# Performance work log

Measured on AMD Instinct MI355X. Metric: run time of the kernel, lower is better.

## Reference

```python
import jax, jax.numpy as jnp
from jax import lax
import numpy as np

D_MODEL = 1024
BATCH = 2
SEQ = 8192
DEPTH = 1
DEC_BATCH = 128
DEC_SEQ = 8
PAST_LEN = 2048
PAGE_SIZE = 128

H_FOX = 8
DH_FOX = 64
FOX_BLOCK = 128
FOX_BIAS_CENTER = 2.0
H_GLA = 4
DK_GLA = 64
DV_GLA = 128
GLA_GATE_RANK = 16
GLA_TAU = 16.0
GLA_CHUNK = 64
N_MEM = 256
H_MEM = 4
DH_MEM = D_MODEL // H_MEM
N_KEYS = 128
N_EXPERTS = N_KEYS * N_KEYS
H_PEER = 8
D_KEY = 256
PEER_TOPK = 16
PEER_BLOCK = 256

EPS = 1e-6
NEG_INF = -1e30
FOX_W = H_FOX * DH_FOX
GLA_KW = H_GLA * DK_GLA
GLA_VW = H_GLA * DV_GLA
MIX_W = FOX_W + GLA_VW
IN_SIZES = (FOX_W, FOX_W, FOX_W, H_FOX, GLA_KW, GLA_KW, GLA_VW, GLA_GATE_RANK, GLA_VW)
D_IN = sum(IN_SIZES)


def rmsnorm(x, g):
    xf = x.astype(jnp.float32)
    y = xf * lax.rsqrt(jnp.mean(xf * xf, axis=-1, keepdims=True) + EPS)
    return (y * g.astype(jnp.float32)).astype(x.dtype)


def mixer_inputs(h, w_in, b_fox_f, w_gla_gate2, b_gla_gate):
    B, L, _ = h.shape
    splits = [int(s) for s in np.cumsum(IN_SIZES)[:-1]]
    fq, fk, fv, ff, gq, gk, gv, gg, gr = jnp.split(h @ w_in, splits, axis=-1)
    fq = fq.reshape(B, L, H_FOX, DH_FOX)
    fk = fk.reshape(B, L, H_FOX, DH_FOX)
    fv = fv.reshape(B, L, H_FOX, DH_FOX)
    logf = jax.nn.log_sigmoid((ff + b_fox_f).astype(jnp.float32))
    gq = gq.reshape(B, L, H_GLA, DK_GLA) * (DK_GLA ** -0.5)
    gk = gk.reshape(B, L, H_GLA, DK_GLA)
    gv = gv.reshape(B, L, H_GLA, DV_GLA)
    z = (gg @ w_gla_gate2 + b_gla_gate).astype(jnp.float32)
    log_a = (jax.nn.log_sigmoid(z) / GLA_TAU).reshape(B, L, H_GLA, DK_GLA)
    return fq, fk, fv, logf, gq, gk, gv, log_a, gr


def fox_prompt(q, k, v, logf):
    B, L, H, Dh = q.shape
    scale = Dh ** -0.5
    c_t = jnp.cumsum(logf, axis=1).transpose(0, 2, 1)
    nb = L // FOX_BLOCK
    qb = q.reshape(B, nb, FOX_BLOCK, H, Dh).transpose(1, 0, 2, 3, 4)
    cb = c_t.reshape(B, H, nb, FOX_BLOCK).transpose(2, 0, 1, 3)
    starts = jnp.arange(nb, dtype=jnp.int32) * FOX_BLOCK
    k_pos = jnp.arange(L, dtype=jnp.int32)

    def block(args):
        qi, ci, s0 = args
        s = jnp.einsum('bqhd,bkhd->bhqk', qi, k).astype(jnp.float32) * scale
        s = s + ci[..., :, None] - c_t[:, :, None, :]
        q_pos = s0 + jnp.arange(FOX_BLOCK, dtype=jnp.int32)
        s = jnp.where(k_pos[None, :] <= q_pos[:, None], s, NEG_INF)
        p = jax.nn.softmax(s, axis=-1).astype(v.dtype)
        return jnp.einsum('bhqk,bkhd->bqhd', p, v)

    o = lax.map(block, (qb, cb, starts))
    return o.transpose(1, 0, 2, 3, 4).reshape(B, L, H * Dh)


def fox_sample(q, k, v, logf, k_past, v_past, logf_past):
    B, L, H, Dh = q.shape
    P = k_past.shape[1]
    scale = Dh ** -0.5
    c_past = jnp.cumsum(logf_past.astype(jnp.float32), axis=1).transpose(0, 2, 1)
    c_new = c_past[:, :, -1:] + jnp.cumsum(logf, axis=1).transpose(0, 2, 1)
    s_past = jnp.einsum('bqhd,bkhd->bhqk', q, k_past).astype(jnp.float32) * scale
    s_past = s_past + c_new[..., :, None] - c_past[:, :, None, :]
    s_new = jnp.einsum('bqhd,bkhd->bhqk', q, k).astype(jnp.float32) * scale
    s_new = s_new + c_new[..., :, None] - c_new[:, :, None, :]
    s_new = jnp.where(jnp.tril(jnp.ones((L, L), dtype=bool)), s_new, NEG_INF)
    p = jax.nn.softmax(jnp.concatenate([s_past, s_new], axis=-1), axis=-1).astype(v.dtype)
    o = jnp.einsum('bhqk,bkhd->bqhd', p[..., :P], v_past) + jnp.einsum('bhqk,bkhd->bqhd', p[..., P:], v)
    return o.reshape(B, L, H * Dh)


def gla_chunk_size(L):
    return GLA_CHUNK if L % GLA_CHUNK == 0 else L


def gla_chunked(q, k, v, log_a, s0, chunk):
    B, L, H, dk = q.shape
    dv = v.shape[-1]
    n = L // chunk

    def blk(t):
        return t.astype(jnp.float32).reshape(B, n, chunk, H, t.shape[-1]).transpose(0, 3, 1, 2, 4)

    q, k, v, la = blk(q), blk(k), blk(v), blk(log_a)
    b = jnp.cumsum(la, axis=3)
    b_last = b[:, :, :, -1:, :]
    q_dec = q * jnp.exp(b)
    att = jnp.einsum('bhncd,bhnsd->bhncs', q_dec, k * jnp.exp(-b))
    att = jnp.where(jnp.tril(jnp.ones((chunk, chunk), dtype=bool)), att, 0.0)
    o_intra = jnp.einsum('bhncs,bhnse->bhnce', att, v)
    chunk_kv = jnp.einsum('bhnsd,bhnse->nbhde', k * jnp.exp(b_last - b), v)
    decay = jnp.exp(b_last[:, :, :, 0, :]).transpose(2, 0, 1, 3)

    def step(S, inp):
        dec, kv = inp
        return dec[..., None] * S + kv, S

    s_final, s_prev = lax.scan(step, s0.astype(jnp.float32), (decay, chunk_kv))
    o_inter = jnp.einsum('bhncd,nbhde->bhnce', q_dec, s_prev)
    o = (o_intra + o_inter).transpose(0, 2, 3, 1, 4).reshape(B, L, H, dv)
    return o, s_final


def mix_out(fox_o, gla_o, gr, g_gla_out, w_out):
    B, L = fox_o.shape[:2]
    gla_n = rmsnorm(gla_o, g_gla_out.reshape(H_GLA, DV_GLA)).reshape(B, L, GLA_VW)
    gla_n = gla_n * jax.nn.silu(gr.astype(jnp.float32))
    merged = jnp.concatenate([fox_o, gla_n.astype(fox_o.dtype)], axis=-1)
    return merged @ w_out


def memory_kv(mem, g_mem, w_mem_k, w_mem_v):
    B, M, _ = mem.shape
    m = rmsnorm(mem, g_mem)
    return (m @ w_mem_k).reshape(B, M, H_MEM, DH_MEM), (m @ w_mem_v).reshape(B, M, H_MEM, DH_MEM)


def cross_attn(h, mk, mv, w_q, w_o):
    B, L, _ = h.shape
    q = (h @ w_q).reshape(B, L, H_MEM, DH_MEM)
    s = jnp.einsum('blhd,bmhd->bhlm', q, mk).astype(jnp.float32) * (DH_MEM ** -0.5)
    p = jax.nn.softmax(s, axis=-1).astype(mv.dtype)
    o = jnp.einsum('bhlm,bmhd->blhd', p, mv).reshape(B, L, H_MEM * DH_MEM)
    return o @ w_o


def peer_ffn(h, w_q, subkeys, u, v):
    shp = h.shape
    hf = h.reshape(-1, shp[-1])
    T = hf.shape[0]
    pad = (-T) % PEER_BLOCK
    hp = jnp.pad(hf, ((0, pad), (0, 0))).reshape(-1, PEER_BLOCK, shp[-1])

    def block(hb):
        q = (hb @ w_q).reshape(PEER_BLOCK, H_PEER, 2, D_KEY // 2)
        s1 = jnp.einsum('thd,kd->thk', q[:, :, 0], subkeys[0]).astype(jnp.float32)
        s2 = jnp.einsum('thd,kd->thk', q[:, :, 1], subkeys[1]).astype(jnp.float32)
        v1, i1 = lax.top_k(s1, PEER_TOPK)
        v2, i2 = lax.top_k(s2, PEER_TOPK)
        cand = (v1[..., :, None] + v2[..., None, :]).reshape(PEER_BLOCK, H_PEER, PEER_TOPK * PEER_TOPK)
        sc, ci = lax.top_k(cand, PEER_TOPK)
        e = (jnp.take_along_axis(i1, ci // PEER_TOPK, axis=-1) * N_KEYS
             + jnp.take_along_axis(i2, ci % PEER_TOPK, axis=-1))
        g = jax.nn.softmax(sc, axis=-1)
        a = jax.nn.gelu(jnp.einsum('thkd,td->thk', u[e], hb).astype(jnp.float32))
        w = (g * a).astype(hb.dtype)
        return jnp.einsum('thk,thkd->td', w, v[e])

    out = lax.map(block, hp).reshape(-1, shp[-1])[:T]
    return out.reshape(shp)


def setup_inputs(seed: int = 0) -> dict:
    key = jax.random.key(seed)
    ks = iter(jax.random.split(key, 32))

    def nrm(shape, scale):
        return jax.random.normal(next(ks), shape, jnp.float32) * scale

    def gain(shape):
        return 1.0 + nrm(shape, 0.02)

    n_pages = PAST_LEN // PAGE_SIZE
    n_pool = (DEC_BATCH * n_pages * 5) // 4
    x_prompt = nrm((BATCH, SEQ, D_MODEL), 1.0)
    x_sample = nrm((DEC_BATCH, DEC_SEQ, D_MODEL), 1.0)
    cache_fox_k = nrm((DEPTH, n_pool, PAGE_SIZE, H_FOX, DH_FOX), 1.0)
    cache_fox_v = nrm((DEPTH, n_pool, PAGE_SIZE, H_FOX, DH_FOX), 1.0)
    cache_fox_logf = jax.nn.log_sigmoid(FOX_BIAS_CENTER + nrm((DEPTH, n_pool, PAGE_SIZE, H_FOX), 1.0))
    state_gla = nrm((DEPTH, DEC_BATCH, H_GLA, DK_GLA, DV_GLA), 1.0)
    cache_mem_k = nrm((DEPTH, DEC_BATCH, N_MEM, H_MEM, DH_MEM), 1.0)
    cache_mem_v = nrm((DEPTH, DEC_BATCH, N_MEM, H_MEM, DH_MEM), 1.0)
    page_table = jax.random.permutation(next(ks), n_pool)[:DEC_BATCH * n_pages]
    page_table = page_table.reshape(DEC_BATCH, n_pages).astype(jnp.int32)
    mem_prompt = nrm((BATCH, N_MEM, D_MODEL), 1.0)
    return {
        'x_prompt': x_prompt,
        'x_sample': x_sample,
        'cache_fox_k': cache_fox_k,
        'cache_fox_v': cache_fox_v,
        'cache_fox_logf': cache_fox_logf,
        'state_gla': state_gla,
        'cache_mem_k': cache_mem_k,
        'cache_mem_v': cache_mem_v,
        'page_table': page_table,
        'mem_prompt': mem_prompt,
        'g_mix': gain((DEPTH, D_MODEL)),
        'w_in': nrm((DEPTH, D_MODEL, D_IN), D_MODEL ** -0.5),
        'b_fox_f': FOX_BIAS_CENTER + nrm((DEPTH, H_FOX), 0.1),
        'w_gla_gate2': nrm((DEPTH, GLA_GATE_RANK, GLA_KW), GLA_GATE_RANK ** -0.5),
        'b_gla_gate': nrm((DEPTH, GLA_KW), 0.1),
        'g_gla_out': gain((DEPTH, GLA_VW)),
        'w_out': nrm((DEPTH, MIX_W, D_MODEL), MIX_W ** -0.5),
        'g_cross': gain((DEPTH, D_MODEL)),
        'g_mem': gain((DEPTH, D_MODEL)),
        'w_mem_k': nrm((DEPTH, D_MODEL, H_MEM * DH_MEM), D_MODEL ** -0.5),
        'w_mem_v': nrm((DEPTH, D_MODEL, H_MEM * DH_MEM), D_MODEL ** -0.5),
        'w_cross_q': nrm((DEPTH, D_MODEL, H_MEM * DH_MEM), D_MODEL ** -0.5),
        'w_cross_o': nrm((DEPTH, H_MEM * DH_MEM, D_MODEL), D_MODEL ** -0.5),
        'g_ffn': gain((DEPTH, D_MODEL)),
        'peer_w_q': nrm((DEPTH, D_MODEL, H_PEER * D_KEY), D_MODEL ** -0.5),
        'peer_subkeys': nrm((DEPTH, 2, N_KEYS, D_KEY // 2), (D_KEY // 2) ** -0.5),
        'peer_u': nrm((DEPTH, N_EXPERTS, D_MODEL), D_MODEL ** -0.5),
        'peer_v': nrm((DEPTH, N_EXPERTS, D_MODEL), D_MODEL ** -0.5),
        'g_final': gain((D_MODEL,)),
    }


def reference(x_prompt, x_sample, cache_fox_k, cache_fox_v, cache_fox_logf, state_gla,
              cache_mem_k, cache_mem_v, page_table, mem_prompt, g_mix, w_in, b_fox_f,
              w_gla_gate2, b_gla_gate, g_gla_out, w_out, g_cross, g_mem, w_mem_k, w_mem_v,
              w_cross_q, w_cross_o, g_ffn, peer_w_q, peer_subkeys, peer_u, peer_v, g_final):
    xp, xs = x_prompt, x_sample
    Bp, Lp = xp.shape[:2]
    Bs, Ls = xs.shape[:2]
    fk_p, fv_p, fl_p, gs_p, mk_p, mv_p = [], [], [], [], [], []
    fk_s, fv_s, fl_s, gs_s = [], [], [], []
# ... rest of the reference not shown
```

## Files before the change

### kernel.hip

```cpp
#define PH_MAX 13
#include <hip/hip_runtime.h>
#include <cstdio>
#include <cstdint>

namespace pg8 {
#define PG8_LAS __attribute__((address_space(3)))
typedef unsigned short bf16_t;
typedef short bf16x8 __attribute__((ext_vector_type(8)));
typedef float f32x4 __attribute__((ext_vector_type(4)));
typedef unsigned u32x4 __attribute__((ext_vector_type(4)));
typedef unsigned u32x2 __attribute__((ext_vector_type(2)));
constexpr int BM = 256, BK = 64, HALF = 128, HTB = HALF * BK * 2  , STAGE_BYTES = 8 * HTB, NXCD = 8, WGM = 8;

__host__ __device__ __forceinline__ int lds_byte(int r, int c) { const int st = (r >> 4) * 2 + (c >> 5), rr = r & 15, cc = c & 31, ob = rr * 64 + cc * 2; return st * 1024 + (ob ^ (((ob >> 9) & 1) << 5)); }
__host__ __device__ __forceinline__ void stage_rc(int b, int& R, int& C) { const int st = b / 1024, sb = b % 1024, swz = sb ^ (((sb >> 9) & 1) << 5); R = (st >> 1) * 16 + swz / 64; C = (st & 1) * 32 + (swz % 64) / 2; }

struct Unit { int pm, pn; };
struct Gemm { const bf16_t* A; const bf16_t* Bt; int lda, ldb, K; };

struct StaticOrder {
    int nM, nN, nwg, G, c;
    __host__ __device__ void init(int M, int N, int G_, int c_) { nM = M / BM; nN = N / BM; nwg = nM * nN; G = G_; c = c_; }
    __host__ __device__ bool next(int i, Unit& u) const {
        const long L = (long)i * G + c; if (L >= nwg) return false;
// ... 534 lines not shown
    for (int t = F.tid >> 6; t < nt; t += 8) { float z = bb;
#pragma unroll
        for (int q = 0; q < 4; ++q) { const f32x4 g4 = *(const LAS f32x4*)(GGS + t * 16 + 4 * q); z += g4.x * wc[4 * q] + g4.y * wc[4 * q + 1] + g4.z * wc[4 * q + 2] + g4.w * wc[4 * q + 3]; }
        LA[t * 64 + dk] = log_sigmoid(z) * (1.f / 16.f); }
}
__device__ __forceinline__ void gla_cumsum64(const Frame& F, LAS float* LA, LAS float* SEG) {
    const int dk = F.lane, w = F.wave; float v[8]; float run = 0.f;
#pragma unroll
    for (int i = 0; i < 8; ++i) { run += LA[(8 * w + i) * 64 + dk]; v[i] = run; }
    SEG[w * 64 + dk] = run;
    __syncthreads();
    float pre = 0.f;
    for (int j = 0; j < w; ++j) pre += SEG[j * 64 + dk];
#pragma unroll
    for (int i = 0; i < 8; ++i) LA[(8 * w + i) * 64 + dk] = v[i] + pre;
    __syncthreads();
}
__device__ __forceinline__ void gla_g1_unit(const Frame& F, const Args& a, int u) {
    unsigned char* ws = a.ws;
    const int b = u >> 9, h = (u >> 7) & 3, n = u & 127; const int row0 = b * SEQ + n * 64;
    LAS float* LA = (LAS float*)F.lds; LAS float* KR = LA + 4096; LAS float* SEG = KR + 4096; LAS float* GGS = SEG + 512; LAS float* VS = GGS + 1024;
#pragma unroll
    for (int i = 0; i < 16; ++i) { const int e = F.tid + NTHR * i; VS[e] = ((const float*)(ws + WS_GV))[(size_t)(row0 + (e >> 7)) * 512 + h * 128 + (e & 127)]; }
    gla_gate_tile(F, (const float*)(ws + WS_GG), (const float*)a.in[I_WG2], (const float*)a.in[I_BG], row0, h, 64, LA, GGS);
    __syncthreads();
    gla_cumsum64(F, LA, SEG);
    if (F.tid < 64) ((float*)(ws + WS_GDEC))[(size_t)((b * 4 + h) * 128 + n) * 64 + F.tid] = __expf(LA[63 * 64 + F.tid]);
    const float* gk = (const float*)(ws + WS_GK); float* bbuf = (float*)(ws + WS_BB);
#pragma unroll
    for (int i = 0; i < 8; ++i) { const int e = F.tid + NTHR * i; const int t = e >> 6, dk = e & 63; const float bb = LA[e]; bbuf[(size_t)(row0 + t) * 256 + h * 64 + dk] = bb;
        KR[e] = gk[(size_t)(row0 + t) * 256 + h * 64 + dk] * __expf(LA[63 * 64 + dk] - bb); }
    __syncthreads();
    {
        const int dvq = F.tid & 31, dkq = F.tid >> 5; float acc[4][4];
#pragma unroll
        for (int i = 0; i < 4; ++i)
#pragma unroll
            for (int j = 0; j < 4; ++j) acc[i][j] = 0.f;
#pragma unroll 8
        for (int t = 0; t < 64; ++t) { const f32x4 v4 = *(const LAS f32x4*)(VS + t * 128 + 4 * dvq), k4 = *(const LAS f32x4*)(KR + t * 64 + 4 * dkq);
#pragma unroll
            for (int i = 0; i < 4; ++i)
#pragma unroll
                for (int j = 0; j < 4; ++j) acc[i][j] += k4[i] * v4[j]; }
        float* kv = (float*)(ws + WS_GKV) + ((size_t)((b * 4 + h) * 128 + n) * 64 + 4 * dkq) * 128 + 4 * dvq;
#pragma unroll
        for (int i = 0; i < 4; ++i) *(f32x4*)(kv + (size_t)i * 128) = (f32x4){acc[i][0], acc[i][1], acc[i][2], acc[i][3]};
    }
    __syncthreads();
}
__device__ __forceinline__ void gla_scan(const Frame& F, const Args& a) {
    int tid = F.wave * 64 + lane_id(); asm volatile("" : "+v"(tid));
    if (tid >= 256) return;
    for (int e = F.vcu * 256 + tid; e < 65536; e += F.G * 256) {
// ... 125 lines not shown
#define FOX_KB(t_, pos_) (-LOG2E * ((lcp[pos_] + __shfl(pbx, (t_) >> 2)) - cref))
    const int NT = (q0 + 256) / 64;
    int t0 = 0;
    {
        float kn = (lane < 32) ? FN[((b * 8 + h) * 32 + lane) * 2 + 1] : 0.f;
#pragma unroll
        for (int o = 1; o < 64; o <<= 1) kn = fmaxf(kn, __shfl_xor(kn, o));
        const float qk2 = 2.f * sqrtf(FN[((b * 8 + h) * 32 + qb) * 2]) * sqrtf(kn) * 1.01f;
        const int nbefore = q0 / 64;
        int found = -1;
        for (int base = 0; base < nbefore && found < 0; base += 64) {
            const int tl = nbefore - 1 - base - lane;
            const int tlc = tl < 0 ? 0 : tl; const float kbl = -LOG2E * ((lcp[tlc * 64 + 63] + __shfl(pbx, tlc >> 2)) - cref);
            const bool dead = (tl >= 0) && (qk2 + kbl < -FOX_SKIP);
            const unsigned long long bm = __ballot(dead);
            if (bm) found = nbefore - 1 - base - (int)__builtin_ctzll(bm);
        }
        t0 = found + 1;
        t0 = __builtin_amdgcn_readfirstlane(t0);
    }
    const int kkey = tid & 63, kch = tid >> 6, vkey = tid >> 3, vch = tid & 7;
    const bf16* ksrc = KF + (rowbase + kkey) * 512 + h * 64 + kch * 8;
    const bf16* vsrc = VF + (rowbase + vkey) * 512 + h * 64 + vch * 8;
    v4u kreg = *(const v4u*)(ksrc + (size_t)t0 * 64 * 512), vreg = *(const v4u*)(vsrc + (size_t)t0 * 64 * 512); float kbreg = FOX_KB(t0, t0 * 64 + (tid & 63));
    float m_run = -INFINITY, l_run = 0.f; f32x16 o0 = {}, o1 = {};
    const int qpos = q0 + wid * 32 + r32;
    const int vbase = (4 * hi + ((lane & 15) >> 2)) * 192 + (16 * ((lane >> 4) & 1) + 4 * (lane & 3)) * 2;
    for (int t = t0; t < NT; ++t) {
        __syncthreads();
        *(LAS v4u*)(Ks + kch * 1024 + kkey * 16) = kreg; *(LAS v4u*)(Vs + vkey * 192 + vch * 16) = vreg; if (tid < 64) KBs[tid] = kbreg;
        __syncthreads();
        if (t + 1 < NT) { kreg = *(const v4u*)(ksrc + (size_t)(t + 1) * 64 * 512); vreg = *(const v4u*)(vsrc + (size_t)(t + 1) * 64 * 512); kbreg = FOX_KB(t + 1, (t + 1) * 64 + (tid & 63)); }
        const int k0 = t * 64;
        if (k0 > q0 + wid * 32 + 31) continue;
        f32x16 p0 = {}, p1 = {};
#pragma unroll
        for (int d0 = 0; d0 < 4; ++d0) {
            const bf16x8 a0 = *(const LAS bf16x8*)(Ks + (2 * d0 + hi) * 1024 + r32 * 16), a1 = *(const LAS bf16x8*)(Ks + (2 * d0 + hi) * 1024 + r32 * 16 + 512);
            p0 = __builtin_amdgcn_mfma_f32_32x32x16_bf16(a0, qr[d0], p0, 0, 0, 0); p1 = __builtin_amdgcn_mfma_f32_32x32x16_bf16(a1, qr[d0], p1, 0, 0, 0);
        }
#pragma unroll
        for (int g = 0; g < 4; ++g) { const f32x4 ba = *(const LAS f32x4*)(KBs + 8 * g + 4 * hi), bb = *(const LAS f32x4*)(KBs + 32 + 8 * g + 4 * hi);
#pragma unroll
            for (int i = 0; i < 4; ++i) { p0[4 * g + i] += ba[i]; p1[4 * g + i] += bb[i]; } }
        if (k0 + 63 > q0 + wid * 32) {
#pragma unroll
            for (int r = 0; r < 16; ++r) { const int key = k0 + crow(r, hi); if (key > qpos) p0[r] = -INFINITY; if (key + 32 > qpos) p1[r] = -INFINITY; }
        }
        float mx = fmaxf(p0[0], p1[0]);
#pragma unroll
        for (int r = 1; r < 16; ++r) mx = fmaxf(mx, fmaxf(p0[r], p1[r]));
        mx = fmaxf(mx, __shfl_xor(mx, 32));
        const float m_new = fmaxf(m_run, mx), alpha = fexp2(m_run - m_new); m_run = m_new;
        float ls = 0.f;
#pragma unroll
        for (int r = 0; r < 16; ++r) { p0[r] = fexp2(p0[r] - m_new); p1[r] = fexp2(p1[r] - m_new); ls += p0[r] + p1[r]; }
        l_run = l_run * alpha + ls;
        if (hi == 0) WSF[r32] = alpha;
#pragma unroll
        for (int g = 0; g < 4; ++g) { const f32x4 al = *(const LAS f32x4*)(WSF + 8 * g + 4 * hi);
#pragma unroll
            for (int i = 0; i < 4; ++i) { o0[4 * g + i] *= al[i]; o1[4 * g + i] *= al[i]; } }
        v4u pw[4];
#pragma unroll
        for (int j = 0; j < 4; ++j) { pw[0][j] = pg8::cvt_pk_bf16(p0[2 * j], p0[2 * j + 1]); pw[1][j] = pg8::cvt_pk_bf16(p0[8 + 2 * j], p0[8 + 2 * j + 1]);
                                      pw[2][j] = pg8::cvt_pk_bf16(p1[2 * j], p1[2 * j + 1]); pw[3][j] = pg8::cvt_pk_bf16(p1[8 + 2 * j], p1[8 + 2 * j + 1]); }
#pragma unroll
        for (int ks = 0; ks < 4; ++ks) {
            const bf16x8 pa = __builtin_bit_cast(bf16x8, pw[ks]);
#pragma unroll
            for (int d0 = 0; d0 < 2; ++d0) {
                const s16x4 lo = lds_tr16(Vs + vbase + ks * 16 * 192 + d0 * 64), hi4 = lds_tr16(Vs + vbase + ks * 16 * 192 + 8 * 192 + d0 * 64);
                const bf16x8 vb = (bf16x8){lo[0], lo[1], lo[2], lo[3], hi4[0], hi4[1], hi4[2], hi4[3]};
                if (d0 == 0) o0 = __builtin_amdgcn_mfma_f32_32x32x16_bf16(pa, vb, o0, 0, 0, 0); else o1 = __builtin_amdgcn_mfma_f32_32x32x16_bf16(pa, vb, o1, 0, 0, 0);
            }
        }
    }
    l_run += __shfl_xor(l_run, 32);
    if (hi == 0) WSF[r32] = 1.f / l_run;
    bf16* Ow = merged + (rowbase + q0 + wid * 32) * DM + h * 64 + r32;
#pragma unroll
    for (int g = 0; g < 4; ++g) { const f32x4 rl = *(const LAS f32x4*)(WSF + 8 * g + 4 * hi);
#pragma unroll
        for (int i = 0; i < 4; ++i) { const int r = 4 * g + i; const int row = crow(r, hi);
            Ow[(size_t)row * DM] = (bf16)f2bf(o0[r] * rl[i]); Ow[(size_t)row * DM + 32] = (bf16)f2bf(o1[r] * rl[i]); } }
    __syncthreads();
#undef FOX_KB
}

template <int D> struct DecW {
    static constexpr int KS = D / 32;
    static constexpr int LPK = D / 4;
    static constexpr int KPI = 64 / LPK;
    float m[4], l[4]; float o[8][4];
};
template <int D>
__device__ __forceinline__ void dec_init(DecW<D>& w) {
#pragma unroll
    for (int i = 0; i < 4; ++i) { w.m[i] = -INFINITY; w.l[i] = 0.f; }
// ... 169 lines not shown
        for (int j = 0; j < 8; ++j) { const float x = lf[j * 8]; cn += (j <= key) ? x : 0.f; }
        const float* Kb = a.out + O_FKS + (size_t)(bs * LS) * 512 + h * 64; const float* Vb = a.out + O_FVS + (size_t)(bs * LS) * 512 + h * 64;
        dec_chunk<64, 1, 1>(w, qa, Kb, Vb, 512, nullptr, -cn * LOG2E, PL, ln);
        if (F.wave != 0) {
#pragma unroll
            for (int i = 0; i < 4; ++i) w.l[i] = 0.f;
#pragma unroll
            for (int q = 0; q < 8; ++q)
#pragma unroll
                for (int j = 0; j < 4; ++j) w.o[q][j] = 0.f; }
    }
    const int* pt = (const int*)a.in[I_PT];
    float spx; { const float ptv = (ln < 16) ? ((const float*)(ws + WS_MISC + 2 * MiB))[(bs * 8 + h) * NPAGES + ln] : 0.f; float v = ptv;
#pragma unroll
        for (int o = 1; o < 16; o <<= 1) { const float t = __builtin_bit_cast(float, __builtin_amdgcn_ds_bpermute((ln + o) << 2, __builtin_bit_cast(int, v))); if (ln + o < 16) v += t; }
        spx = v - ptv; }
#if defined(OLD_FOXS)
#pragma unroll 1
    for (int pp = 0; pp < 4; ++pp) { const int p = F.wave * 2 + (pp >> 1), hf = pp & 1; const int pg = __builtin_amdgcn_readfirstlane(pt[bs * NPAGES + p]);
        const float* Kb = (const float*)a.in[I_CFK] + (((size_t)pg * PAGE + hf * 64) * 8 + h) * 64; const float* Vb = (const float*)a.in[I_CFV] + (((size_t)pg * PAGE + hf * 64) * 8 + h) * 64;
        dec_chunk<64, 4, 0>(w, qa, Kb, Vb, 512, (const float*)(ws + WS_SUF) + (size_t)(bs * 8 + h) * PASTL + p * PAGE + hf * 64, __builtin_bit_cast(float, __builtin_amdgcn_ds_bpermute(p << 2, __builtin_bit_cast(int, spx))), PL, ln); }
#else
#pragma unroll 1
    for (int pp = 1; pp >= 0; --pp) { const int p = F.wave * 2 + pp; const int pg = __builtin_amdgcn_readfirstlane(pt[bs * NPAGES + p]);
        const float* Kb = (const float*)a.in[I_CFK] + ((size_t)pg * PAGE * 8 + h) * 64; const float* Vb = (const float*)a.in[I_CFV] + ((size_t)pg * PAGE * 8 + h) * 64;
        dec_page_fox(w, qa, Kb, Vb, (const float*)(ws + WS_SUF) + (size_t)(bs * 8 + h) * PASTL + p * PAGE, __builtin_bit_cast(float, __builtin_amdgcn_ds_bpermute(p << 2, __builtin_bit_cast(int, spx))), PL, ln); }
#endif
    dec_park<64>(w, CB + F.wave * WSTR, ln);
    __syncthreads();
    dec_combine<64>(F.wave * 64 + ln, CB, (bf16*)(ws + WS_MERGED) + (size_t)(TP + bs * LS) * DM + h * 64, DM);
    __syncthreads();
}
__device__ __forceinline__ void cross_sample_unit(const Frame& F, const Args& a, int u) {
    unsigned char* ws = a.ws; const int bs = u >> 2, h = u & 3;
    LAS float* PL = (LAS float*)F.lds + F.wave * DEC_PL; LAS float* CB = (LAS float*)F.lds + 8 * DEC_PL; constexpr int WSTR = 16 + 8 * 256;
    bf16x8 qa[8]; dec_load_q<256>(qa, (const bf16*)(ws + WS_QC) + (size_t)(TP + bs * LS) * DM + h * 256, DM, F.lane);
    DecW<256> w; dec_init(w);
    const float* Kb = (const float*)a.in[I_CMK] + ((size_t)(bs * 256 + F.wave * 32) * 4 + h) * 256; const float* Vb = (const float*)a.in[I_CMV] + ((size_t)(bs * 256 + F.wave * 32) * 4 + h) * 256;
#pragma unroll 1
    for (int c = 0; c < 2; ++c) dec_chunk<256, 1, 0>(w, qa, Kb + (size_t)c * 16 * 1024, Vb + (size_t)c * 16 * 1024, 1024, nullptr, 0.f, PL, F.lane);
    dec_park<256>(w, CB + F.wave * WSTR, F.lane);
    __syncthreads();
    dec_combine<256>(F.tid, CB, (bf16*)(ws + WS_OC) + (size_t)(TP + bs * LS) * DM + h * 256, DM);
    __syncthreads();
}


// ... 269 lines not shown
    if (c < 16) { ci = 0; cj = c; } else if (c < 24) { ci = 1; cj = c - 16; } else if (c < 29) { ci = 2; cj = c - 24; } else if (c < 33) { ci = 3; cj = c - 29; }
    else if (c < 36) { ci = 4; cj = c - 33; } else if (c < 38) { ci = 5; cj = c - 36; } else if (c < 40) { ci = 6; cj = c - 38; } else if (c < 42) { ci = 7; cj = c - 40; } else if (c < 50) { ci = c - 34; cj = 0; } else { ci = 0; cj = 0; }
}
__device__ __forceinline__ void peer_phase(const Frame& F, const Args& a) {
    LAS unsigned* TOPS = (LAS unsigned*)F.lds + F.wave * 256;
    const int j16 = F.lane & 15; int ci0, cj0, ci1, cj1, ci2, cj2, ci3, cj3;
    cand_ij(j16, ci0, cj0); cand_ij(j16 + 16, ci1, cj1); cand_ij(j16 + 32, ci2, cj2); cand_ij(j16 + 48, ci3, cj3);
    const bool cv3 = (j16 + 48) < 50;
    const int gw = F.vcu * NWAVES + F.wave, NGW = F.G * NWAVES;
    const int nfull = TA / NGW, rem = TA - nfull * NGW;
#pragma unroll 1
    for (int i = 0; i < nfull; ++i) peer_token<false>(F, a, gw + i * NGW, TOPS, ci0, cj0, ci1, cj1, ci2, cj2, ci3, cj3, cv3, 0, nullptr);
    if (rem == 4 * F.G) {
        __syncthreads();
        peer_token<true>(F, a, nfull * NGW + F.vcu * 4 + (F.wave >> 1), TOPS, ci0, cj0, ci1, cj1, ci2, cj2, ci3, cj3, cv3, F.wave & 1, (LAS float*)F.lds + 8 * 256 + (F.wave >> 1) * 1024);
    } else {
        const int row = gw + nfull * NGW; if (row < TA) peer_token<false>(F, a, row, TOPS, ci0, cj0, ci1, cj1, ci2, cj2, ci3, cj3, cv3, 0, nullptr);
    }
}


template <class EpiS>
__device__ __forceinline__ void skinny_tile(const Frame& F, const bf16* A, int lda, const bf16* Bt, int ldb, int tm, int tn, const EpiS& E) {
    const int lane = F.lane, r32 = lane & 31, hi = lane >> 5, w = F.wave;
    const bf16* ap = A + (size_t)(tm * 64 + r32) * lda + w * 128 + 8 * hi;
    const bf16* bp = Bt + (size_t)(tn * 64 + r32) * ldb + w * 128 + 8 * hi;
    v4u af[2][8], bfr[2][8];
#pragma unroll
    for (int ks = 0; ks < 8; ++ks) {
        af[0][ks] = *(const v4u*)(ap + ks * 16); af[1][ks] = *(const v4u*)(ap + (size_t)32 * lda + ks * 16);
        bfr[0][ks] = *(const v4u*)(bp + ks * 16); bfr[1][ks] = *(const v4u*)(bp + (size_t)32 * ldb + ks * 16); }
    f32x16 acc[2][2];
#pragma unroll
    for (int i = 0; i < 2; ++i)
#pragma unroll
        for (int j = 0; j < 2; ++j) acc[i][j] = f32x16{};
#pragma unroll
    for (int ks = 0; ks < 8; ++ks)
#pragma unroll
        for (int i = 0; i < 2; ++i)
#pragma unroll
            for (int j = 0; j < 2; ++j) acc[i][j] = __builtin_amdgcn_mfma_f32_32x32x16_bf16(__builtin_bit_cast(bf16x8, af[i][ks]), __builtin_bit_cast(bf16x8, bfr[j][ks]), acc[i][j], 0, 0, 0);
    LAS float* PS = (LAS float*)F.lds + w * 4096;
#pragma unroll
    for (int i = 0; i < 2; ++i)
#pragma unroll
        for (int j = 0; j < 2; ++j)
#pragma unroll
            for (int r = 0; r < 16; ++r) PS[(32 * i + crow(r, hi)) * 64 + 32 * j + r32] = acc[i][j][r];
    __syncthreads();
    {
        const int row = F.tid >> 3, c8 = (F.tid & 7) * 8; const LAS float* P0 = (const LAS float*)F.lds + row * 64 + c8;
        f32x4 s0 = *(const LAS f32x4*)P0, s1 = *(const LAS f32x4*)(P0 + 4);
#pragma unroll
        for (int ww = 1; ww < 8; ++ww) { s0 += *(const LAS f32x4*)(P0 + ww * 4096); s1 += *(const LAS f32x4*)(P0 + ww * 4096 + 4); }
        float v[8] = {s0.x, s0.y, s0.z, s0.w, s1.x, s1.y, s1.z, s1.w};
        E(tm * 64 + row, tn * 64 + c8, v, F.tid);
    }
    __syncthreads();
}
struct EpiSk {
    float* d32; int ld32; bf16* d16; int ld16; float sc16;
    const float* res; int ldr;
    const float* gcol; float* ssq; const float* rsq;
    __device__ __forceinline__ void operator()(int row, int col, float (&v)[8], int tid) const {
        if (rsq) { const float rs = rsqrtf(rsq[row] * (1.f / 1024.f) + EPS);
#pragma unroll
            for (int i = 0; i < 8; ++i) v[i] *= rs; }
        if (res) { const f32x4 a = *(const f32x4*)(res + (size_t)row * ldr + col), b = *(const f32x4*)(res + (size_t)row * ldr + col + 4);
            v[0] += a.x; v[1] += a.y; v[2] += a.z; v[3] += a.w; v[4] += b.x; v[5] += b.y; v[6] += b.z; v[7] += b.w; }
        if (d32) { *(f32x4*)(d32 + (size_t)row * ld32 + col) = (f32x4){v[0], v[1], v[2], v[3]}; *(f32x4*)(d32 + (size_t)row * ld32 + col + 4) = (f32x4){v[4], v[5], v[6], v[7]}; }
        if (ssq) { float ss = 0.f;
#pragma unroll
            for (int i = 0; i < 8; ++i) ss += v[i] * v[i];
            ss += __shfl_xor(ss, 1); ss += __shfl_xor(ss, 2); ss += __shfl_xor(ss, 4);
            if ((tid & 7) == 0) atomicAdd(ssq + row, ss); }
        if (d16) { float w8[8];
#pragma unroll
            for (int i = 0; i < 8; ++i) w8[i] = v[i];
            if (gcol) { const f32x4 a = *(const f32x4*)(gcol + col), b = *(const f32x4*)(gcol + col + 4); w8[0] *= a.x; w8[1] *= a.y; w8[2] *= a.z; w8[3] *= a.w; w8[4] *= b.x; w8[5] *= b.y; w8[6] *= b.z; w8[7] *= b.w; }
            v4u o; o.x = pg8::cvt_pk_bf16(w8[0] * sc16, w8[1] * sc16); o.y = pg8::cvt_pk_bf16(w8[2] * sc16, w8[3] * sc16); o.z = pg8::cvt_pk_bf16(w8[4] * sc16, w8[5] * sc16); o.w = pg8::cvt_pk_bf16(w8[6] * sc16, w8[7] * sc16);
            *(v4u*)(d16 + (size_t)row * ld16 + col) = o; }
    }
};


#ifndef PH_MAX
#define PH_MAX 99
#endif
__global__ void __launch_bounds__(NTHR, 2) mega_fwd(Args args) {
    extern __shared__ __attribute__((aligned(16))) unsigned char lds_raw[];
    Frame F;
    F.lds = (LAS unsigned char*)lds_raw;
    F.wave = __builtin_amdgcn_readfirstlane((int)threadIdx.x >> 6); F.lane = lane_id(); F.tid = F.wave * 64 + F.lane;
    F.G = gridDim.x; { const int bx = blockIdx.x; F.vcu = (F.G % 8 == 0) ? (bx % 8) * (F.G / 8) + bx / 8 : bx; }
    volatile LAS unsigned* MISC = (volatile LAS unsigned*)(F.lds + MISC_OFF);
    LAS unsigned long long* ARGP = (LAS unsigned long long*)(F.lds + ARGS_OFF);
    for (int u = F.tid; u < (LDS_BYTES - LDSCTL_OFF) / 4; u += NTHR) ((LAS unsigned*)(F.lds + LDSCTL_OFF))[u] = 0u;
    __syncthreads();
    if (F.tid == 0) {
        ARGP[0] = (unsigned long long)args.in[0];
        ARGP[1] = (unsigned long long)args.in[1];
        ARGP[2] = (unsigned long long)args.in[2];
        ARGP[3] = (unsigned long long)args.in[3];
        ARGP[4] = (unsigned long long)args.in[4];
        ARGP[5] = (unsigned long long)args.in[5];
        ARGP[6] = (unsigned long long)args.in[6];
// ... 67 lines not shown
    GRID_BAR();
#endif
#if PH_MAX >= 2
    asm volatile("; ===PHASE 2===");
    { PHASE_ARGS;
    {
        const int gw = F.vcu * NWAVES + F.wave, NGW = F.G * NWAVES;
        for (int it = gw; it < 512; it += NGW) fox_norms_item(F, (const bf16*)(ws + WS_QF), (const bf16*)(ws + WS_KF), out + O_LFP, (float*)(ws + WS_MISC + MiB), (float*)(ws + WS_KBIAS), (float*)(ws + WS_MISC + MiB + 65536), it);
        for (int it = gw; it < NB_S * NPAGES; it += NGW) fox_suffix_item(F, (const float*)A.in[I_CFL], (const int*)A.in[I_PT], (float*)(ws + WS_SUF), (float*)(ws + WS_MISC + 2 * MiB), it);
        for (int u = F.vcu; u < 1024; u += F.G) gla_g1_unit(F, A, u);
        for (int u = F.vcu; u < 512; u += F.G) gla_sample_unit(F, A, u);
    }
    }
    GRID_BAR();
#endif
#if PH_MAX >= 3
    asm volatile("; ===PHASE 3===");
    { PHASE_ARGS;
    gla_scan(F, A);
    __syncthreads();
    for (int i = F.vcu; i < 256; i += F.G) { const int bh = i >> 4, s = i & 15;
        fox_attn_unit(F, (const bf16*)(ws + WS_QF), (const bf16*)(ws + WS_KF), (const bf16*)(ws + WS_VF), (const float*)(ws + WS_KBIAS), (const float*)(ws + WS_MISC + MiB + 65536), (const float*)(ws + WS_MISC + MiB), (bf16*)(ws + WS_MERGED), bh >> 3, bh & 7, s);
        fox_attn_unit(F, (const bf16*)(ws + WS_QF), (const bf16*)(ws + WS_KF), (const bf16*)(ws + WS_VF), (const float*)(ws + WS_KBIAS), (const float*)(ws + WS_MISC + MiB + 65536), (const float*)(ws + WS_MISC + MiB), (bf16*)(ws + WS_MERGED), bh >> 3, bh & 7, 31 - s); }
    for (int u = F.vcu; u < 1024; u += F.G) fox_sample_unit(F, A, u);
    }
    GRID_BAR();
#endif
#if PH_MAX >= 4
    asm volatile("; ===PHASE 4===");
    { PHASE_ARGS;
    for (int u = F.vcu; u < 1024; u += F.G) gla_g3_unit(F, A, u);
    }
    GRID_BAR();
#endif
#if PH_MAX >= 5
    asm volatile("; ===PHASE 5===");
    { PHASE_ARGS;
    {
        pg8::Gemm g{(const bf16*)(ws + WS_MERGED), (const bf16*)(ws + WS_WOUT), DM, DM, DM};
        pg8::StaticOrder S; S.init(TP, DM, F.G, (int)blockIdx.x);
        EpiGen E{(float*)(ws + WS_X1), DM, (bf16*)(ws + WS_HB), DM, 1.f, (const float*)A.in[I_XP], (const float*)A.in[I_XS], TP, DM, (const float*)A.in[I_GCROSS], (float*)(ws + WS_SS), nullptr};
        pg8::gemm_phase(F.lds, g, S, E, F.wave);
        __syncthreads();
        EpiSk Es{(float*)(ws + WS_X1) + (size_t)TP * DM, DM, (bf16*)(ws + WS_HB) + (size_t)TP * DM, DM, 1.f, (const float*)A.in[I_XS], DM, (const float*)A.in[I_GCROSS], (float*)(ws + WS_SS) + TP, nullptr};
        for (int t = F.vcu; t < 256; t += F.G) skinny_tile(F, (const bf16*)(ws + WS_MERGED) + (size_t)TP * DM, DM, (const bf16*)(ws + WS_WOUT), DM, t >> 4, t & 15, Es);
    }
    }
    GRID_BAR();
#endif
#if PH_MAX >= 7
    asm volatile("; ===PHASE 7===");
    { PHASE_ARGS;
    {
        pg8::Gemm g{(const bf16*)(ws + WS_HB), (const bf16*)(ws + WS_WCQ), DM, DM, DM};
        pg8::StaticOrder S; S.init(TP, DM, F.G, (int)blockIdx.x);
        EpiGen E{nullptr, 0, (bf16*)(ws + WS_QC), DM, C2C, nullptr, nullptr, 0, 0, nullptr, nullptr, (const float*)(ws + WS_SS)};
        pg8::gemm_phase(F.lds, g, S, E, F.wave);
        __syncthreads();
        EpiSk Es{nullptr, 0, (bf16*)(ws + WS_QC) + (size_t)TP * DM, DM, C2C, nullptr, 0, nullptr, nullptr, (const float*)(ws + WS_SS) + TP};
        for (int t = F.vcu; t < 256; t += F.G) skinny_tile(F, (const bf16*)(ws + WS_HB) + (size_t)TP * DM, DM, (const bf16*)(ws + WS_WCQ), DM, t >> 4, t & 15, Es);
    }
    }
    GRID_BAR();
#endif
#if PH_MAX >= 8
    asm volatile("; ===PHASE 8===");
    { PHASE_ARGS;
    {
        const int u = (int)blockIdx.x, b = (u >> 7) & 1, h = (u >> 5) & 3, pnl = u & 31;
        const size_t roff = ((size_t)b * SEQ + pnl * 256) * DM + h * 256;
        pg8::Gemm g{(const bf16*)(ws + WS_QC) + roff, (const bf16*)(ws + WS_MK16) + (size_t)(b * 256) * DM + h * 256, DM, DM, 256};
        pg8::SingleUnit S{u < 256 ? 1 : 0, {0, 0}};
        EpiSoftmaxP E{ARGP};
        pg8::gemm_phase(F.lds, g, S, E, F.wave);
        VM_WAIT(); __syncthreads();
        {
            pg8::Gemm g2{(const bf16*)(ws + WS_PC) + roff, (const bf16*)(ws + WS_MVT16) + (size_t)(h * 256) * 512 + b * 256, DM, 512, 256};
            EpiGen E2{nullptr, 0, (bf16*)(ws + WS_OC) + roff, DM, 1.f, nullptr, nullptr, 0, 0, nullptr, nullptr, nullptr};
            pg8::gemm_phase(F.lds, g2, S, E2, F.wave);
        }
        __syncthreads();
        for (int v = F.vcu; v < 512; v += F.G) cross_sample_unit(F, A, v);
    }
    }
    GRID_BAR();
#endif
#if PH_MAX >= 10
    asm volatile("; ===PHASE 10===");
    { PHASE_ARGS;
    {
        pg8::Gemm g{(const bf16*)(ws + WS_OC), (const bf16*)(ws + WS_WCO), DM, DM, DM};
        pg8::StaticOrder S; S.init(TP, DM, F.G, (int)blockIdx.x);
        EpiGen E{(float*)(ws + WS_X2), DM, (bf16*)(ws + WS_HB), DM, 1.f, (const float*)(ws + WS_X1), (const float*)(ws + WS_X1), TA, DM, (const float*)A.in[I_GFFN], (float*)(ws + WS_SS) + TA, nullptr};
        pg8::gemm_phase(F.lds, g, S, E, F.wave);
        __syncthreads();
        EpiSk Es{(float*)(ws + WS_X2) + (size_t)TP * DM, DM, (bf16*)(ws + WS_HB) + (size_t)TP * DM, DM, 1.f, (const float*)(ws + WS_X1) + (size_t)TP * DM, DM, (const float*)A.in[I_GFFN], (float*)(ws + WS_SS) + TA + TP, nullptr};
        for (int t = F.vcu; t < 256; t += F.G) skinny_tile(F, (const bf16*)(ws + WS_OC) + (size_t)TP * DM, DM, (const bf16*)(ws + WS_WCO), DM, t >> 4, t & 15, Es);
    }
    }
    GRID_BAR();
#endif
#if PH_MAX >= 12
    asm volatile("; ===PHASE 12===");
    { PHASE_ARGS;
    {
        pg8::Gemm g{(const bf16*)(ws + WS_HB), (const bf16*)(ws + WS_WPK), DM, DM, DM};
        pg8::StaticOrder S; S.init(TP, 2048, F.G, (int)blockIdx.x);
        EpiGen E{nullptr, 0, (bf16*)(ws + WS_SC), 2048, 1.f, nullptr, nullptr, 0, 0, nullptr, nullptr, (const float*)(ws + WS_SS) + TA};
        pg8::gemm_phase(F.lds, g, S, E, F.wave);
        __syncthreads();
        EpiSk Es{nullptr, 0, (bf16*)(ws + WS_SC) + (size_t)TP * 2048, 2048, 1.f, nullptr, 0, nullptr, nullptr, (const float*)(ws + WS_SS) + TA + TP};
        for (int t = F.vcu; t < 512; t += F.G) skinny_tile(F, (const bf16*)(ws + WS_HB) + (size_t)TP * DM, DM, (const bf16*)(ws + WS_WPK), DM, t >> 5, t & 31, Es);
    }
    }
    GRID_BAR();
#endif
#if PH_MAX >= 13
    asm volatile("; ===PHASE 13===");
    { PHASE_ARGS;
    peer_phase(F, A);
    }
#endif
#if PH_MAX < 13
    {   PHASE_ARGS;
        const int gw = F.vcu * NWAVES + F.wave, NGW = F.G * NWAVES;
        for (int m = gw; m < TA; m += NGW) {
            const float* x = m < TP ? (const float*)A.in[I_XP] + (size_t)m * DM : (const float*)A.in[I_XS] + (size_t)(m - TP) * DM;
            float* y = m < TP ? out + O_YP + (size_t)m * DM : out + O_YS + (size_t)(m - TP) * DM;
            for (int j = 0; j < 4; ++j) ((f32x4*)y)[F.lane + 64 * j] = ((const f32x4*)x)[F.lane + 64 * j];
        }
    }
#endif

}

// ... 23 lines not shown
```

Before: 1.700 ms.

## Double-buffer FoX tiles, switch skinny GEMM to 16x16 MFMA, rebalance phase work

Several independent changes. The FoX prompt attention loop now double-buffers its K/V tiles in LDS, prefetching two tiles ahead, and skips output rescaling when no row's max changed. The bias is loaded into the accumulator before the MFMAs instead of being added afterwards. The GLA chunk unit prefetches its key values into registers before the gate computation. The skinny decode GEMM moves from 32x32x16 to 16x16x32 MFMA tiles with a remapped tile order, sample FoX and GLA work are interleaved across even and odd CUs, cross-sample units are split before and after the prompt GEMM, and decode page order is changed. Together these aim to cut load latency, load imbalance and barrier stalls, at the cost of more LDS and registers.

New measurement: 1.664 ms. 1.02x faster.

```diff
diff --git a/kernel.hip b/kernel.hip
--- a/kernel.hip
+++ b/kernel.hip
@@ -580,14 +580,17 @@
     LAS float* LA = (LAS float*)F.lds; LAS float* KR = LA + 4096; LAS float* SEG = KR + 4096; LAS float* GGS = SEG + 512; LAS float* VS = GGS + 1024;
 #pragma unroll
     for (int i = 0; i < 16; ++i) { const int e = F.tid + NTHR * i; VS[e] = ((const float*)(ws + WS_GV))[(size_t)(row0 + (e >> 7)) * 512 + h * 128 + (e & 127)]; }
+    float gkv[8];
+#pragma unroll
+    for (int i = 0; i < 8; ++i) { const int e = F.tid + NTHR * i; gkv[i] = ((const float*)(ws + WS_GK))[(size_t)(row0 + (e >> 6)) * 256 + h * 64 + (e & 63)]; }
     gla_gate_tile(F, (const float*)(ws + WS_GG), (const float*)a.in[I_WG2], (const float*)a.in[I_BG], row0, h, 64, LA, GGS);
     __syncthreads();
     gla_cumsum64(F, LA, SEG);
     if (F.tid < 64) ((float*)(ws + WS_GDEC))[(size_t)((b * 4 + h) * 128 + n) * 64 + F.tid] = __expf(LA[63 * 64 + F.tid]);
-    const float* gk = (const float*)(ws + WS_GK); float* bbuf = (float*)(ws + WS_BB);
+    float* bbuf = (float*)(ws + WS_BB);
 #pragma unroll
     for (int i = 0; i < 8; ++i) { const int e = F.tid + NTHR * i; const int t = e >> 6, dk = e & 63; const float bb = LA[e]; bbuf[(size_t)(row0 + t) * 256 + h * 64 + dk] = bb;
-        KR[e] = gk[(size_t)(row0 + t) * 256 + h * 64 + dk] * __expf(LA[63 * 64 + dk] - bb); }
+        KR[e] = gkv[i] * __expf(LA[63 * 64 + dk] - bb); }
     __syncthreads();
     {
         const int dvq = F.tid & 31, dkq = F.tid >> 5; float acc[4][4];
@@ -759,27 +762,36 @@
     const int kkey = tid & 63, kch = tid >> 6, vkey = tid >> 3, vch = tid & 7;
     const bf16* ksrc = KF + (rowbase + kkey) * 512 + h * 64 + kch * 8;
     const bf16* vsrc = VF + (rowbase + vkey) * 512 + h * 64 + vch * 8;
-    v4u kreg = *(const v4u*)(ksrc + (size_t)t0 * 64 * 512), vreg = *(const v4u*)(vsrc + (size_t)t0 * 64 * 512); float kbreg = FOX_KB(t0, t0 * 64 + (tid & 63));
+    v4u kreg[2], vreg[2]; float kbreg[2];
+#pragma unroll
+    for (int hb = 0; hb < 2; ++hb) { const int tt = (t0 + hb < NT) ? t0 + hb : t0;
+        kreg[hb] = *(const v4u*)(ksrc + (size_t)tt * 64 * 512); vreg[hb] = *(const v4u*)(vsrc + (size_t)tt * 64 * 512); kbreg[hb] = FOX_KB(tt, tt * 64 + (tid & 63)); }
     float m_run = -INFINITY, l_run = 0.f; f32x16 o0 = {}, o1 = {};
     const int qpos = q0 + wid * 32 + r32;
     const int vbase = (4 * hi + ((lane & 15) >> 2)) * 192 + (16 * ((lane >> 4) & 1) + 4 * (lane & 3)) * 2;
-    for (int t = t0; t < NT; ++t) {
+    LAS unsigned char* const Ks0 = Ks; LAS unsigned char* const Vs0 = Vs; LAS float* const KBs0 = KBs;
+    __syncthreads();
+    for (int t2 = t0; t2 < NT; t2 += 2) {
+#pragma unroll
+      for (int hb = 0; hb < 2; ++hb) {
+        const int t = t2 + hb;
+        if (t < NT) {
+        LAS unsigned char* const Ks = Ks0 + hb * 28672; LAS unsigned char* const Vs = Vs0 + hb * 28672; LAS float* const KBs = (LAS float*)((LAS unsigned char*)KBs0 + hb * 28672);
+        *(LAS v4u*)(Ks + kch * 1024 + kkey * 16) = kreg[hb]; *(LAS v4u*)(Vs + vkey * 192 + vch * 16) = vreg[hb]; if (tid < 64) KBs[tid] = kbreg[hb];
         __syncthreads();
-        *(LAS v4u*)(Ks + kch * 1024 + kkey * 16) = kreg; *(LAS v4u*)(Vs + vkey * 192 + vch * 16) = vreg; if (tid < 64) KBs[tid] = kbreg;
-        __syncthreads();
-        if (t + 1 < NT) { kreg = *(const v4u*)(ksrc + (size_t)(t + 1) * 64 * 512); vreg = *(const v4u*)(vsrc + (size_t)(t + 1) * 64 * 512); kbreg = FOX_KB(t + 1, (t + 1) * 64 + (tid & 63)); }
+        if (t + 2 < NT) { kreg[hb] = *(const v4u*)(ksrc + (size_t)(t + 2) * 64 * 512); vreg[hb] = *(const v4u*)(vsrc + (size_t)(t + 2) * 64 * 512); kbreg[hb] = FOX_KB(t + 2, (t + 2) * 64 + (tid & 63)); }
         const int k0 = t * 64;
-        if (k0 > q0 + wid * 32 + 31) continue;
-        f32x16 p0 = {}, p1 = {};
+        if (k0 <= q0 + wid * 32 + 31) {
+        f32x16 p0, p1;
+#pragma unroll
+        for (int g = 0; g < 4; ++g) { const f32x4 ba = *(const LAS f32x4*)(KBs + 8 * g + 4 * hi), bb = *(const LAS f32x4*)(KBs + 32 + 8 * g + 4 * hi);
+#pragma unroll
+            for (int i = 0; i < 4; ++i) { p0[4 * g + i] = ba[i]; p1[4 * g + i] = bb[i]; } }
 #pragma unroll
         for (int d0 = 0; d0 < 4; ++d0) {
             const bf16x8 a0 = *(const LAS bf16x8*)(Ks + (2 * d0 + hi) * 1024 + r32 * 16), a1 = *(const LAS bf16x8*)(Ks + (2 * d0 + hi) * 1024 + r32 * 16 + 512);
             p0 = __builtin_amdgcn_mfma_f32_32x32x16_bf16(a0, qr[d0], p0, 0, 0, 0); p1 = __builtin_amdgcn_mfma_f32_32x32x16_bf16(a1, qr[d0], p1, 0, 0, 0);
         }
-#pragma unroll
-        for (int g = 0; g < 4; ++g) { const f32x4 ba = *(const LAS f32x4*)(KBs + 8 * g + 4 * hi), bb = *(const LAS f32x4*)(KBs + 32 + 8 * g + 4 * hi);
-#pragma unroll
-            for (int i = 0; i < 4; ++i) { p0[4 * g + i] += ba[i]; p1[4 * g + i] += bb[i]; } }
         if (k0 + 63 > q0 + wid * 32) {
 #pragma unroll
             for (int r = 0; r < 16; ++r) { const int key = k0 + crow(r, hi); if (key > qpos) p0[r] = -INFINITY; if (key + 32 > qpos) p1[r] = -INFINITY; }
@@ -793,11 +805,13 @@
 #pragma unroll
         for (int r = 0; r < 16; ++r) { p0[r] = fexp2(p0[r] - m_new); p1[r] = fexp2(p1[r] - m_new); ls += p0[r] + p1[r]; }
         l_run = l_run * alpha + ls;
-        if (hi == 0) WSF[r32] = alpha;
-#pragma unroll
-        for (int g = 0; g < 4; ++g) { const f32x4 al = *(const LAS f32x4*)(WSF + 8 * g + 4 * hi);
-#pragma unroll
-            for (int i = 0; i < 4; ++i) { o0[4 * g + i] *= al[i]; o1[4 * g + i] *= al[i]; } }
+        if (__ballot(alpha != 1.f) != 0ull) {
+            if (hi == 0) WSF[r32] = alpha;
+#pragma unroll
+            for (int g = 0; g < 4; ++g) { const f32x4 al = *(const LAS f32x4*)(WSF + 8 * g + 4 * hi);
+#pragma unroll
+                for (int i = 0; i < 4; ++i) { o0[4 * g + i] *= al[i]; o1[4 * g + i] *= al[i]; } }
+        }
         v4u pw[4];
 #pragma unroll
         for (int j = 0; j < 4; ++j) { pw[0][j] = pg8::cvt_pk_bf16(p0[2 * j], p0[2 * j + 1]); pw[1][j] = pg8::cvt_pk_bf16(p0[8 + 2 * j], p0[8 + 2 * j + 1]);
@@ -812,6 +826,9 @@
                 if (d0 == 0) o0 = __builtin_amdgcn_mfma_f32_32x32x16_bf16(pa, vb, o0, 0, 0, 0); else o1 = __builtin_amdgcn_mfma_f32_32x32x16_bf16(pa, vb, o1, 0, 0, 0);
             }
         }
+        }
+        }
+      }
     }
     l_run += __shfl_xor(l_run, 32);
     if (hi == 0) WSF[r32] = 1.f / l_run;
@@ -1027,7 +1044,8 @@
         dec_chunk<64, 4, 0>(w, qa, Kb, Vb, 512, (const float*)(ws + WS_SUF) + (size_t)(bs * 8 + h) * PASTL + p * PAGE + hf * 64, __builtin_bit_cast(float, __builtin_amdgcn_ds_bpermute(p << 2, __builtin_bit_cast(int, spx))), PL, ln); }
 #else
 #pragma unroll 1
-    for (int pp = 1; pp >= 0; --pp) { const int p = F.wave * 2 + pp; const int pg = __builtin_amdgcn_readfirstlane(pt[bs * NPAGES + p]);
+    for (int pp = 1; pp >= 0; --pp) { const int p = pp ? (NPAGES - 1 - F.wave) : F.wave;
+        const int pg = __builtin_amdgcn_readfirstlane(pt[bs * NPAGES + p]);
         const float* Kb = (const float*)a.in[I_CFK] + ((size_t)pg * PAGE * 8 + h) * 64; const float* Vb = (const float*)a.in[I_CFV] + ((size_t)pg * PAGE * 8 + h) * 64;
         dec_page_fox(w, qa, Kb, Vb, (const float*)(ws + WS_SUF) + (size_t)(bs * 8 + h) * PASTL + p * PAGE, __builtin_bit_cast(float, __builtin_amdgcn_ds_bpermute(p << 2, __builtin_bit_cast(int, spx))), PL, ln); }
 #endif
@@ -1343,32 +1361,30 @@
 
 template <class EpiS>
 __device__ __forceinline__ void skinny_tile(const Frame& F, const bf16* A, int lda, const bf16* Bt, int ldb, int tm, int tn, const EpiS& E) {
-    const int lane = F.lane, r32 = lane & 31, hi = lane >> 5, w = F.wave;
-    const bf16* ap = A + (size_t)(tm * 64 + r32) * lda + w * 128 + 8 * hi;
-    const bf16* bp = Bt + (size_t)(tn * 64 + r32) * ldb + w * 128 + 8 * hi;
-    v4u af[2][8], bfr[2][8];
-#pragma unroll
-    for (int ks = 0; ks < 8; ++ks) {
-        af[0][ks] = *(const v4u*)(ap + ks * 16); af[1][ks] = *(const v4u*)(ap + (size_t)32 * lda + ks * 16);
-        bfr[0][ks] = *(const v4u*)(bp + ks * 16); bfr[1][ks] = *(const v4u*)(bp + (size_t)32 * ldb + ks * 16); }
-    f32x16 acc[2][2];
-#pragma unroll
-    for (int i = 0; i < 2; ++i)
-#pragma unroll
-        for (int j = 0; j < 2; ++j) acc[i][j] = f32x16{};
-#pragma unroll
-    for (int ks = 0; ks < 8; ++ks)
-#pragma unroll
-        for (int i = 0; i < 2; ++i)
-#pragma unroll
-            for (int j = 0; j < 2; ++j) acc[i][j] = __builtin_amdgcn_mfma_f32_32x32x16_bf16(__builtin_bit_cast(bf16x8, af[i][ks]), __builtin_bit_cast(bf16x8, bfr[j][ks]), acc[i][j], 0, 0, 0);
+    const int lane = F.lane, fr = lane & 15, fq = lane >> 4, w = F.wave;
+    const bf16* ap = A + (size_t)(tm * 64 + fr) * lda + w * 128 + 8 * fq;
+    const bf16* bp = Bt + (size_t)(tn * 64 + fr) * ldb + w * 128 + 8 * fq;
+    v4u af[4][4], bfr[4][4];
+#pragma unroll
+    for (int m = 0; m < 4; ++m)
+#pragma unroll
+        for (int ks = 0; ks < 4; ++ks) { af[m][ks] = *(const v4u*)(ap + (size_t)(16 * m) * lda + ks * 32); bfr[m][ks] = *(const v4u*)(bp + (size_t)(16 * m) * ldb + ks * 32); }
+    f32x4 acc[4][4];
+#pragma unroll
+    for (int m = 0; m < 4; ++m)
+#pragma unroll
+        for (int n = 0; n < 4; ++n) acc[m][n] = (f32x4){0.f, 0.f, 0.f, 0.f};
+#pragma unroll
+    for (int ks = 0; ks < 4; ++ks)
+#pragma unroll
+        for (int m = 0; m < 4; ++m)
+#pragma unroll
+            for (int n = 0; n < 4; ++n) acc[m][n] = __builtin_amdgcn_mfma_f32_16x16x32_bf16(__builtin_bit_cast(bf16x8, bfr[n][ks]), __builtin_bit_cast(bf16x8, af[m][ks]), acc[m][n], 0, 0, 0);
     LAS float* PS = (LAS float*)F.lds + w * 4096;
 #pragma unroll
-    for (int i = 0; i < 2; ++i)
-#pragma unroll
-        for (int j = 0; j < 2; ++j)
-#pragma unroll
-            for (int r = 0; r < 16; ++r) PS[(32 * i + crow(r, hi)) * 64 + 32 * j + r32] = acc[i][j][r];
+    for (int m = 0; m < 4; ++m)
+#pragma unroll
+        for (int n = 0; n < 4; ++n) *(LAS f32x4*)(PS + (16 * m + fr) * 64 + 16 * n + 4 * fq) = acc[m][n];
     __syncthreads();
     {
         const int row = F.tid >> 3, c8 = (F.tid & 7) * 8; const LAS float* P0 = (const LAS float*)F.lds + row * 64 + c8;
@@ -1404,6 +1420,11 @@
             *(v4u*)(d16 + (size_t)row * ld16 + col) = o; }
     }
 };
+
+#define SK_TM16(t) (4 * (((t) >> 5) >> 1) + (((t) & 31) >> 3))
+#define SK_TN16(t) (8 * (((t) >> 5) & 1) + ((t) & 7))
+#define SK_TM32(t) (4 * ((((t) & 255) >> 5) >> 1) + ((((t) & 31) + 32 * ((t) >> 8)) >> 4))
+#define SK_TN32(t) (16 * ((((t) & 255) >> 5) & 1) + ((((t) & 31) + 32 * ((t) >> 8)) & 15))
 
 
 #ifndef PH_MAX
@@ -1517,14 +1538,19 @@
     for (int i = F.vcu; i < 256; i += F.G) { const int bh = i >> 4, s = i & 15;
         fox_attn_unit(F, (const bf16*)(ws + WS_QF), (const bf16*)(ws + WS_KF), (const bf16*)(ws + WS_VF), (const float*)(ws + WS_KBIAS), (const float*)(ws + WS_MISC + MiB + 65536), (const float*)(ws + WS_MISC + MiB), (bf16*)(ws + WS_MERGED), bh >> 3, bh & 7, s);
         fox_attn_unit(F, (const bf16*)(ws + WS_QF), (const bf16*)(ws + WS_KF), (const bf16*)(ws + WS_VF), (const float*)(ws + WS_KBIAS), (const float*)(ws + WS_MISC + MiB + 65536), (const float*)(ws + WS_MISC + MiB), (bf16*)(ws + WS_MERGED), bh >> 3, bh & 7, 31 - s); }
-    for (int u = F.vcu; u < 1024; u += F.G) fox_sample_unit(F, A, u);
     }
     GRID_BAR();
 #endif
 #if PH_MAX >= 4
     asm volatile("; ===PHASE 4===");
     { PHASE_ARGS;
-    for (int u = F.vcu; u < 1024; u += F.G) gla_g3_unit(F, A, u);
+    if (!(F.vcu & 1)) { for (int u = F.vcu; u < 1024; u += F.G) gla_g3_unit(F, A, u); }
+    }
+    { PHASE_ARGS;
+    for (int u = F.vcu; u < 1024; u += F.G) fox_sample_unit(F, A, u);
+    }
+    { PHASE_ARGS;
+    if (F.vcu & 1) { for (int u = F.vcu; u < 1024; u += F.G) gla_g3_unit(F, A, u); }
     }
     GRID_BAR();
 #endif
@@ -1538,7 +1564,7 @@
         pg8::gemm_phase(F.lds, g, S, E, F.wave);
         __syncthreads();
         EpiSk Es{(float*)(ws + WS_X1) + (size_t)TP * DM, DM, (bf16*)(ws + WS_HB) + (size_t)TP * DM, DM, 1.f, (const float*)A.in[I_XS], DM, (const float*)A.in[I_GCROSS], (float*)(ws + WS_SS) + TP, nullptr};
-        for (int t = F.vcu; t < 256; t += F.G) skinny_tile(F, (const bf16*)(ws + WS_MERGED) + (size_t)TP * DM, DM, (const bf16*)(ws + WS_WOUT), DM, t >> 4, t & 15, Es);
+        for (int t = F.vcu; t < 256; t += F.G) skinny_tile(F, (const bf16*)(ws + WS_MERGED) + (size_t)TP * DM, DM, (const bf16*)(ws + WS_WOUT), DM, SK_TM16(t), SK_TN16(t), Es);
     }
     }
     GRID_BAR();
@@ -1553,7 +1579,7 @@
         pg8::gemm_phase(F.lds, g, S, E, F.wave);
         __syncthreads();
         EpiSk Es{nullptr, 0, (bf16*)(ws + WS_QC) + (size_t)TP * DM, DM, C2C, nullptr, 0, nullptr, nullptr, (const float*)(ws + WS_SS) + TP};
-        for (int t = F.vcu; t < 256; t += F.G) skinny_tile(F, (const bf16*)(ws + WS_HB) + (size_t)TP * DM, DM, (const bf16*)(ws + WS_WCQ), DM, t >> 4, t & 15, Es);
+        for (int t = F.vcu; t < 256; t += F.G) skinny_tile(F, (const bf16*)(ws + WS_HB) + (size_t)TP * DM, DM, (const bf16*)(ws + WS_WCQ), DM, SK_TM16(t), SK_TN16(t), Es);
     }
     }
     GRID_BAR();
@@ -1564,6 +1590,7 @@
     {
         const int u = (int)blockIdx.x, b = (u >> 7) & 1, h = (u >> 5) & 3, pnl = u & 31;
         const size_t roff = ((size_t)b * SEQ + pnl * 256) * DM + h * 256;
+        if (F.vcu & 1) { for (int v = F.vcu; v < 512; v += F.G) cross_sample_unit(F, A, v); }
         pg8::Gemm g{(const bf16*)(ws + WS_QC) + roff, (const bf16*)(ws + WS_MK16) + (size_t)(b * 256) * DM + h * 256, DM, DM, 256};
         pg8::SingleUnit S{u < 256 ? 1 : 0, {0, 0}};
         EpiSoftmaxP E{ARGP};
@@ -1575,7 +1602,7 @@
             pg8::gemm_phase(F.lds, g2, S, E2, F.wave);
         }
         __syncthreads();
-        for (int v = F.vcu; v < 512; v += F.G) cross_sample_unit(F, A, v);
+        if (!(F.vcu & 1)) { for (int v = F.vcu; v < 512; v += F.G) cross_sample_unit(F, A, v); }
     }
     }
     GRID_BAR();
@@ -1590,7 +1617,7 @@
         pg8::gemm_phase(F.lds, g, S, E, F.wave);
         __syncthreads();
         EpiSk Es{(float*)(ws + WS_X2) + (size_t)TP * DM, DM, (bf16*)(ws + WS_HB) + (size_t)TP * DM, DM, 1.f, (const float*)(ws + WS_X1) + (size_t)TP * DM, DM, (const float*)A.in[I_GFFN], (float*)(ws + WS_SS) + TA + TP, nullptr};
-        for (int t = F.vcu; t < 256; t += F.G) skinny_tile(F, (const bf16*)(ws + WS_OC) + (size_t)TP * DM, DM, (const bf16*)(ws + WS_WCO), DM, t >> 4, t & 15, Es);
+        for (int t = F.vcu; t < 256; t += F.G) skinny_tile(F, (const bf16*)(ws + WS_OC) + (size_t)TP * DM, DM, (const bf16*)(ws + WS_WCO), DM, SK_TM16(t), SK_TN16(t), Es);
     }
     }
     GRID_BAR();
@@ -1605,7 +1632,7 @@
         pg8::gemm_phase(F.lds, g, S, E, F.wave);
         __syncthreads();
         EpiSk Es{nullptr, 0, (bf16*)(ws + WS_SC) + (size_t)TP * 2048, 2048, 1.f, nullptr, 0, nullptr, nullptr, (const float*)(ws + WS_SS) + TA + TP};
-        for (int t = F.vcu; t < 512; t += F.G) skinny_tile(F, (const bf16*)(ws + WS_HB) + (size_t)TP * DM, DM, (const bf16*)(ws + WS_WPK), DM, t >> 5, t & 31, Es);
+        for (int t = F.vcu; t < 512; t += F.G) skinny_tile(F, (const bf16*)(ws + WS_HB) + (size_t)TP * DM, DM, (const bf16*)(ws + WS_WPK), DM, SK_TM32(t), SK_TN32(t), Es);
     }
     }
     GRID_BAR();
```
